# Kernel optimization log

Hardware: AMD Instinct MI355X
Metric: run time of the kernel (lower is better)

Reference implementation:

```python
import math
import jax
import jax.numpy as jnp
from jax import lax

D_MODEL = 2048
BATCH = 4
SEQ = 4096
DEPTH = 2

GRID_W = 64
CTX_LEN = 256
HEAD_DIM = 128
ROPE_BASE = 10000.0
EPS = 1e-6
Q_BLOCK = 128

DIFF_HEADS = 8
DIFF_SUB = HEAD_DIM // 2
SWA_HEADS = 8
SWA_KV_HEADS = 2
SWA_GROUP = SWA_HEADS // SWA_KV_HEADS
WINDOW = 128

DIFF_Q = DIFF_HEADS * 2 * DIFF_SUB
DIFF_V = DIFF_HEADS * HEAD_DIM
SWA_Q = SWA_HEADS * HEAD_DIM
SWA_KV = SWA_KV_HEADS * HEAD_DIM
ATTN_IN = 2 * DIFF_Q + DIFF_V + SWA_Q + 2 * SWA_KV
ATTN_MIX = DIFF_V + SWA_Q

HYENA_ORDER = 2
HYENA_WIDTH = D_MODEL
SHORT_CONV = 3
FILTER_EMB = 33
FILTER_BANDS = (FILTER_EMB - 1) // 2
FILTER_HIDDEN = 64
DECAY_FAST = 0.3
DECAY_SLOW = 1.5
DECAY_TARGET = 1e-2

MOE_GROUPS = 4
MOE_PER_GROUP = 8
MOE_EXPERTS = MOE_GROUPS * MOE_PER_GROUP
MOE_TOPK = 2
MOE_FF = 1024
MOE_BLOCK = 256


def _rms_norm(x, g):
    xf = x.astype(jnp.float32)
    y = xf * lax.rsqrt(jnp.mean(xf * xf, axis=-1, keepdims=True) + EPS)
    return (y * g.astype(jnp.float32)).astype(x.dtype)


def _heads(t, n, d):
    b, l, _ = t.shape
    return t.reshape(b, l, n, d).transpose(0, 2, 1, 3)


def _merge(t):
    b, n, l, d = t.shape
    return t.transpose(0, 2, 1, 3).reshape(b, l, n * d)


def _axial_rope(n_tokens, dim):
    n_rows = n_tokens // GRID_W
    row = jnp.repeat(jnp.arange(n_rows, dtype=jnp.float32), GRID_W)
    col = jnp.tile(jnp.arange(GRID_W, dtype=jnp.float32), n_rows)
    n_freq = dim // 4
    inv = ROPE_BASE ** (-jnp.arange(n_freq, dtype=jnp.float32) / n_freq)
    ang = jnp.concatenate([row[:, None] * inv, col[:, None] * inv], axis=-1)
    return jnp.cos(ang), jnp.sin(ang)


def _apply_rope(x, cos, sin):
    b, h, l, d = x.shape
    xp = x.reshape(b, h, l, d // 2, 2).astype(jnp.float32)
    x0, x1 = xp[..., 0], xp[..., 1]
    out = jnp.stack([x0 * cos - x1 * sin, x0 * sin + x1 * cos], axis=-1)
    return out.reshape(b, h, l, d).astype(x.dtype)


def _diff_attend(q, k, v, lam):
    s = jnp.einsum('bhqd,bhkd->bhqk', q, k).astype(jnp.float32)
    p = jax.nn.softmax(s, axis=-1)
    b, h2, nq, nk = p.shape
    p = p.reshape(b, h2 // 2, 2, nq, nk)
    a = p[:, :, 0] - lam * p[:, :, 1]
    return jnp.einsum('bhqk,bhkd->bhqd', a.astype(v.dtype), v)


def _sink_softmax(s, sink):
    m = jnp.maximum(jnp.max(s, axis=-1, keepdims=True), sink)
    e = jnp.exp(s - m)
    return e / (jnp.sum(e, axis=-1, keepdims=True) + jnp.exp(sink - m))


def _window_attend(q, k, v, kc, vc, sink):
    b, _, n, d = q.shape
    nb = n // Q_BLOCK
    span = Q_BLOCK + 2 * WINDOW
    qb = q.reshape(b, SWA_KV_HEADS, SWA_GROUP, nb, Q_BLOCK, d)
    idx = jnp.arange(nb)[:, None] * Q_BLOCK + jnp.arange(span)[None, :]
    pad = ((0, 0), (0, 0), (WINDOW, WINDOW), (0, 0))
    kb = jnp.pad(k, pad)[:, :, idx]
    vb = jnp.pad(v, pad)[:, :, idx]
    key_pos = idx - WINDOW
    rel = jnp.arange(span)[None, :] - jnp.arange(Q_BLOCK)[:, None]
    band = (rel >= 0) & (rel <= 2 * WINDOW)
    inside = (key_pos >= 0) & (key_pos < n)
    mask = band[None] & inside[:, None, :]
    s_loc = jnp.einsum('bhgnqd,bhnkd->bhgnqk', qb, kb).astype(jnp.float32)
    s_loc = jnp.where(mask, s_loc, -jnp.inf)
    s_ctx = jnp.einsum('bhgnqd,bhkd->bhgnqk', qb, kc).astype(jnp.float32)
    n_ctx = kc.shape[2]
    sk = sink.astype(jnp.float32).reshape(1, SWA_KV_HEADS, SWA_GROUP, 1, 1, 1)
    p = _sink_softmax(jnp.concatenate([s_ctx, s_loc], axis=-1), sk).astype(v.dtype)
    o = (jnp.einsum('bhgnqk,bhkd->bhgnqd', p[..., :n_ctx], vc)
         + jnp.einsum('bhgnqk,bhnkd->bhgnqd', p[..., n_ctx:], vb))
    return o.reshape(b, SWA_HEADS, n, d)


def _attention_mixer(h, hc, layer, ctx_live, w_in, w_out, dq_g, dk_g, lq1, lk1, lq2, lk2, dsub_g, sq_g, sk_g, sink):
    f32 = jnp.float32
    b, n, _ = h.shape
    cuts = [DIFF_Q, 2 * DIFF_Q, 2 * DIFF_Q + DIFF_V, 2 * DIFF_Q + DIFF_V + SWA_Q, 2 * DIFF_Q + DIFF_V + SWA_Q + SWA_KV]
    dq, dk, dv, sq, sk, sv = jnp.split(h @ w_in, cuts, axis=-1)
    cq, ck, cv, csq, csk, csv = jnp.split(hc @ w_in, cuts, axis=-1)
    lam_init = 0.8 - 0.6 * math.exp(-0.3 * layer)
    lam = (jnp.exp(jnp.sum((lq1 * lk1).astype(f32))) - jnp.exp(jnp.sum((lq2 * lk2).astype(f32))) + lam_init)
    sd = DIFF_SUB ** -0.5
    ss = HEAD_DIM ** -0.5
    cos_d, sin_d = _axial_rope(n, DIFF_SUB)
    cos_s, sin_s = _axial_rope(n, HEAD_DIM)

    q = _apply_rope(_rms_norm(_heads(dq, 2 * DIFF_HEADS, DIFF_SUB), dq_g), cos_d, sin_d) * sd
    k = _apply_rope(_rms_norm(_heads(dk, 2 * DIFF_HEADS, DIFF_SUB), dk_g), cos_d, sin_d)
    kc = _rms_norm(_heads(ck, 2 * DIFF_HEADS, DIFF_SUB), dk_g)
    vc = _heads(cv, DIFF_HEADS, HEAD_DIM)
    k_all = jnp.concatenate([kc, k], axis=2)
    v_all = jnp.concatenate([vc, _heads(dv, DIFF_HEADS, HEAD_DIM)], axis=2)
    nb = n // Q_BLOCK
    q_blocks = q.reshape(b, 2 * DIFF_HEADS, nb, Q_BLOCK, DIFF_SUB).transpose(2, 0, 1, 3, 4)
    o = lax.map(lambda qb: _diff_attend(qb, k_all, v_all, lam), q_blocks)
    o = o.transpose(1, 2, 0, 3, 4).reshape(b, DIFF_HEADS, n, HEAD_DIM)
    o_diff = _merge(_rms_norm(o, dsub_g) * (1.0 - lam_init))

    q2 = _apply_rope(_rms_norm(_heads(sq, SWA_HEADS, HEAD_DIM), sq_g), cos_s, sin_s) * ss
    k2 = _apply_rope(_rms_norm(_heads(sk, SWA_KV_HEADS, HEAD_DIM), sk_g), cos_s, sin_s)
    kc2 = _rms_norm(_heads(csk, SWA_KV_HEADS, HEAD_DIM), sk_g)
    vc2 = _heads(csv, SWA_KV_HEADS, HEAD_DIM)
    o_swa = _merge(_window_attend(q2, k2, _heads(sv, SWA_KV_HEADS, HEAD_DIM), kc2, vc2, sink))
    y = jnp.concatenate([o_diff, o_swa], axis=-1) @ w_out
    if not ctx_live:
        return y, None

    qc = _rms_norm(_heads(cq, 2 * DIFF_HEADS, DIFF_SUB), dq_g) * sd
    oc_diff = _merge(_rms_norm(_diff_attend(qc, kc, vc, lam), dsub_g) * (1.0 - lam_init))
    nc = hc.shape[1]
    qc2 = (_rms_norm(_heads(csq, SWA_HEADS, HEAD_DIM), sq_g) * ss).reshape(b, SWA_KV_HEADS, SWA_GROUP, nc, HEAD_DIM)
    sc = jnp.einsum('bhgqd,bhkd->bhgqk', qc2, kc2).astype(f32)
    pc = _sink_softmax(sc, sink.astype(f32).reshape(1, SWA_KV_HEADS, SWA_GROUP, 1, 1))
    oc_swa = jnp.einsum('bhgqk,bhkd->bhgqd', pc.astype(vc2.dtype), vc2).reshape(b, SWA_HEADS, nc, HEAD_DIM)
    yc = jnp.concatenate([oc_diff, _merge(oc_swa)], axis=-1) @ w_out
    return y, yc


def _short_conv(u, w, b):
    half = SHORT_CONV // 2
    n = u.shape[1]
    up = jnp.pad(u, ((0, 0), (half, half), (0, 0)))
    out = b
    for j in range(SHORT_CONV):
        out = out + up[:, j:j + n] * w[j]
    return out


def _hyena_filters(n, w1, b1, f1, w2, b2, f2, w3):
    t = jnp.linspace(0.0, 1.0, n, dtype=jnp.float32)[:, None]
    w = 2.0 * math.pi * jnp.arange(n, dtype=jnp.float32) / n
    f = jnp.linspace(1e-4, FILTER_BANDS - 1, FILTER_BANDS, dtype=jnp.float32)
    z = jnp.concatenate([t, jnp.cos(w[:, None] * f), -jnp.sin(w[:, None] * f)], axis=-1).astype(w1.dtype)
    a = jnp.sin(f1 * (z @ w1 + b1))
    a = jnp.sin(f2 * (a @ w2 + b2))
    hf = (a @ w3).astype(jnp.float32)
    max_decay = math.log(DECAY_TARGET) / DECAY_FAST
    min_decay = math.log(DECAY_TARGET) / DECAY_SLOW
    deltas = jnp.tile(jnp.linspace(min_decay, max_decay, HYENA_WIDTH, dtype=jnp.float32), 2 * HYENA_ORDER)
    hf = hf * jnp.exp(-t * jnp.abs(deltas))
    return hf.reshape(n, HYENA_ORDER, 2, HYENA_WIDTH)


def _long_conv(u, h_fwd, h_bwd, bias):
    n = u.shape[1]
    kern = jnp.concatenate([h_fwd, jnp.zeros_like(h_fwd[:1]), h_bwd[1:][::-1]], axis=0)
    uf = jnp.fft.rfft(u.astype(jnp.float32), n=2 * n, axis=1)
    kf = jnp.fft.rfft(kern, n=2 * n, axis=0)
    y = jnp.fft.irfft(uf * kf[None], n=2 * n, axis=1)[:, :n]
    return (y + u.astype(jnp.float32) * bias.astype(jnp.float32)).astype(u.dtype)


def _hyena_mixer(u, w_in, b_in, conv_w, conv_b, fw1, fb1, ff1, fw2, fb2, ff2, fw3, fbias, w_out, b_out):
    n = u.shape[1]
    z = _short_conv(u @ w_in + b_in, conv_w, conv_b)
    v, x1, x2 = jnp.split(z, 3, axis=-1)
    filt = _hyena_filters(n, fw1, fb1, ff1, fw2, fb2, ff2, fw3)
    y = x1 * _long_conv(v, filt[:, 0, 0], filt[:, 0, 1], fbias[0])
    y = x2 * _long_conv(y, filt[:, 1, 0], filt[:, 1, 1], fbias[1])
    return y @ w_out + b_out


def _expert_dispatch(t, expert, gates, w_gate, w_up, w_down):
    n, d = t.shape
    n_assign = n * MOE_TOPK
    flat = expert.reshape(-1)
    order = jnp.argsort(flat)
    e_sorted = flat[order]
    counts = jnp.bincount(flat, length=MOE_EXPERTS)
    padded = (counts + MOE_BLOCK - 1) // MOE_BLOCK * MOE_BLOCK
    pad_end = jnp.cumsum(padded)
    pad_start = pad_end - padded
    start = jnp.cumsum(counts) - counts
    slot_sorted = pad_start[e_sorted] + jnp.arange(n_assign) - start[e_sorted]
    slot = jnp.zeros_like(slot_sorted).at[order].set(slot_sorted)
    n_blocks = -(-n_assign // MOE_BLOCK) + MOE_EXPERTS
    src = jnp.full((n_blocks * MOE_BLOCK,), n, jnp.int32).at[slot].set(jnp.arange(n_assign, dtype=jnp.int32) // MOE_TOPK)
    xb = jnp.concatenate([t, jnp.zeros((1, d), t.dtype)], axis=0)[src].reshape(n_blocks, MOE_BLOCK, d)
    block_e = jnp.minimum(jnp.searchsorted(pad_end, jnp.arange(n_blocks) * MOE_BLOCK, side='right'), MOE_EXPERTS - 1)

    def expert_block(args):
        xs, e = args
        return (jax.nn.silu(xs @ w_gate[e]) * (xs @ w_up[e])) @ w_down[e]

    yb = lax.map(expert_block, (xb, block_e)).reshape(-1, d)
    y = yb[slot].reshape(n, MOE_TOPK, d)
    return jnp.einsum('nkd,nk->nd', y, gates.astype(y.dtype))


def _hier_moe(h, wg1, bg1, wg2, bg2, w_gate, w_up, w_down):
    shape = h.shape
    t = h.reshape(-1, shape[-1])
    n = t.shape[0]
    p_grp = jax.nn.softmax((t @ wg1).astype(jnp.float32) + bg1.astype(jnp.float32), axis=-1)
# ... rest of the reference not shown
```

## Files before the change

kernel.hip:

```cpp
#include <hip/hip_runtime.h>
#include <stdint.h>
#include <string.h>

#ifndef N_LAUNCH_SPLIT
#define N_LAUNCH_SPLIT 0
#endif

typedef unsigned short u16;
typedef __attribute__((ext_vector_type(8))) short bf16x8;
typedef __attribute__((ext_vector_type(4))) float f32x4;
typedef __attribute__((ext_vector_type(16))) float f32x16;
typedef __attribute__((ext_vector_type(4))) unsigned u32x4;
typedef __attribute__((ext_vector_type(2))) unsigned u32x2;
#define DEV __device__ __forceinline__
#define LAS __attribute__((address_space(3)))

constexpr int DM = 2048, NB = 4, SEQ = 4096, NTOK = NB * SEQ, CTXL = 256;
constexpr int RB = CTXL + SEQ;
constexpr int NROW = NB * RB;
constexpr int AIN = 4608;
constexpr int NEXP = 32, FF = 1024, NSLOT = 40960;
constexpr float EPSN = 1e-6f;
constexpr float LOG2E = 1.4426950408889634f;
constexpr int NTHR = 512, NW = 8;
// ... 494 lines not shown
        u32x4 o;
        o.x = cvt_pk_bf16(s[0 * 65], s[1 * 65]); o.y = cvt_pk_bf16(s[2 * 65], s[3 * 65]); o.z = cvt_pk_bf16(s[4 * 65], s[5 * 65]); o.w = cvt_pk_bf16(s[6 * 65], s[7 * 65]);
        *(u32x4*)(dst + (size_t)rowmap(n0 + n) * KP + k0 + kc) = o;
    }
    __syncthreads();
}
DEV void convert_moe_layer(const Params& p, char* lds, int layer, int tid_) {
    float* tl = (float*)lds;
    const int per_e = 512 + 512 + 512;
    for (int j = blockIdx.x; j < NEXP * per_e; j += gridDim.x) {
        const int e = j / per_e, r = j % per_e;
        const size_t eo = (size_t)layer * NEXP + e;
        if (r < 1024) {
            const int up = r >= 512, rr = r & 511, kt = rr >> 4, nt = rr & 15;
            const float* src = (up ? p.w_up : p.w_gate) + eo * DM * FF;
            conv_tile(src, FF, kt * 64, nt * 64, p.wt_gu + (size_t)e * 2048 * 2048, 2048, [&](int n) { return ((n >> 7) << 8) + (n & 127) + (up ? 128 : 0); }, tl, tid_);
        } else {
            const int rr = r - 1024, kt = rr >> 5, nt = rr & 31;
            conv_tile(p.w_down + eo * FF * DM, DM, kt * 64, nt * 64, p.wt_dn + (size_t)e * 2048 * 1024, 1024, [&](int n) { return n; }, tl, tid_);
        }
    }
}
struct CvtBlk {
    float4 v[8]; u16* dst; unsigned dstride;
    DEV void issue(const float* src, unsigned N, u16* dstm, unsigned KP, unsigned w) {
        const unsigned nb8 = N >> 5, rest = w >> 6, k8 = (w & 7u) | ((rest / nb8) << 3), n4 = ((w >> 3) & 7u) | ((rest % nb8) << 3);
        const float* sp = src + (size_t)(k8 * 8u) * N + n4 * 4u;
        dst = dstm + (size_t)(n4 * 4u) * KP + k8 * 8u; dstride = KP;
#pragma unroll
        for (int j = 0; j < 8; ++j) { const f32x4 q_ = __builtin_nontemporal_load((const f32x4*)(sp + (size_t)j * N)); v[j] = make_float4(q_[0], q_[1], q_[2], q_[3]); }
    }
    DEV void finish() {
        u32x4 o;
        o.x = cvt_pk_bf16(v[0].x, v[1].x); o.y = cvt_pk_bf16(v[2].x, v[3].x); o.z = cvt_pk_bf16(v[4].x, v[5].x); o.w = cvt_pk_bf16(v[6].x, v[7].x); __builtin_nontemporal_store(o, (u32x4*)(dst));
        o.x = cvt_pk_bf16(v[0].y, v[1].y); o.y = cvt_pk_bf16(v[2].y, v[3].y); o.z = cvt_pk_bf16(v[4].y, v[5].y); o.w = cvt_pk_bf16(v[6].y, v[7].y); __builtin_nontemporal_store(o, (u32x4*)(dst + dstride));
        o.x = cvt_pk_bf16(v[0].z, v[1].z); o.y = cvt_pk_bf16(v[2].z, v[3].z); o.z = cvt_pk_bf16(v[4].z, v[5].z); o.w = cvt_pk_bf16(v[6].z, v[7].z); __builtin_nontemporal_store(o, (u32x4*)(dst + 2 * dstride));
        o.x = cvt_pk_bf16(v[0].w, v[1].w); o.y = cvt_pk_bf16(v[2].w, v[3].w); o.z = cvt_pk_bf16(v[4].w, v[5].w); o.w = cvt_pk_bf16(v[6].w, v[7].w); __builtin_nontemporal_store(o, (u32x4*)(dst + 3 * dstride));
    }
};
DEV void cvt_dense_matrix(const float* src, unsigned K, unsigned N, u16* dst, unsigned KP, unsigned gtid, unsigned gstride) {
    const unsigned nblk = (K >> 3) * (N >> 2);
    CvtBlk a, b, c;
    unsigned w = gtid;
#pragma unroll 1
    for (; w + 2 * gstride < nblk; w += 3 * gstride) { a.issue(src, N, dst, KP, w); b.issue(src, N, dst, KP, w + gstride); c.issue(src, N, dst, KP, w + 2 * gstride); a.finish(); b.finish(); c.finish(); }
#pragma unroll 1
    for (; w < nblk; w += gstride) { a.issue(src, N, dst, KP, w); a.finish(); }
}
DEV void convert_dense(const Params& p, char* lds, int tid_) {
    const unsigned gtid = blockIdx.x * NTHR + tid_, gstride = gridDim.x * NTHR;
    cvt_dense_matrix(p.attn_w_in, DM, AIN, p.wt_attn_in, DM, gtid, gstride);
    cvt_dense_matrix(p.attn_w_out, DM, DM, p.wt_attn_out, DM, gtid, gstride);
    cvt_dense_matrix(p.hy_w_in, DM, 6144, p.wt_hy_in, DM, gtid, gstride);
    cvt_dense_matrix(p.hy_w_out, DM, DM, p.wt_hy_out, DM, gtid, gstride);
    cvt_dense_matrix(p.flt_w3, 64, 8192, p.wt_w3, 256, gtid, gstride);
    for (int i = blockIdx.x * NTHR + tid_; i < 8192 * 24; i += gridDim.x * NTHR) {
        const int row = i / 24, ch = i % 24;
        *(u32x4*)(p.wt_w3 + (size_t)row * 256 + 64 + ch * 8) = (u32x4){0u, 0u, 0u, 0u};
    }
}

struct CvtJob {
    float4 v[8]; u16* dst; unsigned dstride;
    DEV void issue(const Params& p, int layer, unsigned id) {
        if (id >= NEXP * 3u * 65536u) id = NEXP * 3u * 65536u - 1u;
        const unsigned me = id >> 16, w = id & 65535u, e = me / 3u, mat = me - 3u * e;
        const size_t eo = (size_t)layer * NEXP + e;
        const float* src; unsigned ldn;
        if (mat < 2u) { const unsigned k8 = (w & 7u) | ((w >> 11) << 3), n4 = ((w >> 3) & 7u) | (((w >> 6) & 31u) << 3), n = n4 * 4u;
            src = (mat ? p.w_up : p.w_gate) + eo * DM * FF + (size_t)(k8 * 8u) * FF + n; ldn = FF;
            dst = p.wt_gu + (size_t)e * 2048 * 2048 + (size_t)(((n >> 7) << 8) + (n & 127u) + (mat ? 128u : 0u)) * 2048 + k8 * 8u; dstride = 2048; }
        else { const unsigned k8 = (w & 7u) | ((w >> 12) << 3), n4 = ((w >> 3) & 7u) | (((w >> 6) & 63u) << 3), n = n4 * 4u;
            src = p.w_down + eo * FF * DM + (size_t)(k8 * 8u) * DM + n; ldn = DM;
            dst = p.wt_dn + (size_t)e * 2048 * 1024 + (size_t)n * 1024 + k8 * 8u; dstride = 1024; }
#pragma unroll
        for (int j = 0; j < 8; ++j) { const f32x4 q_ = __builtin_nontemporal_load((const f32x4*)(src + (size_t)j * ldn)); v[j] = make_float4(q_[0], q_[1], q_[2], q_[3]); }
    }
    DEV void finish() {
        u32x4 o;
        o.x = cvt_pk_bf16(v[0].x, v[1].x); o.y = cvt_pk_bf16(v[2].x, v[3].x); o.z = cvt_pk_bf16(v[4].x, v[5].x); o.w = cvt_pk_bf16(v[6].x, v[7].x); __builtin_nontemporal_store(o, (u32x4*)(dst));
        o.x = cvt_pk_bf16(v[0].y, v[1].y); o.y = cvt_pk_bf16(v[2].y, v[3].y); o.z = cvt_pk_bf16(v[4].y, v[5].y); o.w = cvt_pk_bf16(v[6].y, v[7].y); __builtin_nontemporal_store(o, (u32x4*)(dst + dstride));
        o.x = cvt_pk_bf16(v[0].z, v[1].z); o.y = cvt_pk_bf16(v[2].z, v[3].z); o.z = cvt_pk_bf16(v[4].z, v[5].z); o.w = cvt_pk_bf16(v[6].z, v[7].z); __builtin_nontemporal_store(o, (u32x4*)(dst + 2 * dstride));
        o.x = cvt_pk_bf16(v[0].w, v[1].w); o.y = cvt_pk_bf16(v[2].w, v[3].w); o.z = cvt_pk_bf16(v[4].w, v[5].w); o.w = cvt_pk_bf16(v[6].w, v[7].w); __builtin_nontemporal_store(o, (u32x4*)(dst + 3 * dstride));
    }
};
constexpr unsigned CVT_ROUTE_JOBS0 = 16;
constexpr unsigned CVT_ROUTE_JOBS = 16;
DEV void phase_prologue(const Params& p, char* lds, int tid_) {
    const int t = tid_, lane = t & 63, w = t >> 6;
    const int G = gridDim.x, bid = blockIdx.x;
    if (bid == 0 && t < 64) p.cnt[t] = 0u;
    if (bid == 1 && t < 128) { p.gains[t] = t < 64 ? p.diff_q_g[t] : 0.f; p.gains[128 + t] = t < 64 ? p.diff_k_g[t] : 0.f; p.gains[256 + t] = p.swa_q_g[t]; p.gains[384 + t] = p.swa_k_g[t]; }
    if (bid < 192) {
        float* s = (float*)lds;
        float* part = (float*)(lds + 40960);
        float cv[5 * DM / NTHR];
#pragma unroll
        for (int q = 0; q < 5 * DM / NTHR; ++q) { const int r = q / (DM / NTHR), k = (q % (DM / NTHR)) * NTHR + t; cv[q] = r < 4 ? p.c[r * DM + k] : p.c_ctx[k]; }
#pragma unroll
        for (int q = 0; q < 5 * DM / NTHR; ++q) s[q * NTHR + t] = silu(cv[q]);
        __syncthreads();
        for (int u = bid; u < 192; u += G) {
            const int layer = u / 96, col = (u % 96) * 128 + 2 * lane;
            const float* W = p.ada_w + (size_t)layer * DM * 12288 + col;
            float acc[5][2];
#pragma unroll
            for (int r = 0; r < 5; ++r) { acc[r][0] = 0.f; acc[r][1] = 0.f; }
            const int k0 = w * 256;
            for (int k = k0; k < k0 + 256; k += 16) {
                float2 wv[16];
#pragma unroll
                for (int j = 0; j < 16; ++j) wv[j] = *(const float2*)(W + (size_t)(k + j) * 12288);
#pragma unroll
                for (int j = 0; j < 16; ++j)
#pragma unroll
                    for (int r = 0; r < 5; ++r) { const float sv = s[r * DM + k + j]; acc[r][0] += sv * wv[j].x; acc[r][1] += sv * wv[j].y; }
// ... 478 lines not shown
        float4 v[8]; row_load(xin + (size_t)rr * DM, v, lane);
        u32x2 pa[8], pb[8]; float4 g2[8];
#pragma unroll
        for (int i = 0; i < 8; ++i) { const int c = 4 * lane + 256 * i; pa[i] = *(const u32x2*)(ya + c); pb[i] = *(const u32x2*)(yb + c); g2[i] = *(const float4*)(md + 10240 + c); }
        { const int rn = rr + gridDim.x * NW; if (rn < NTOK) { nga = p.gatev[rn * 2]; ngb = p.gatev[rn * 2 + 1]; nr0 = p.route[2 * rn]; nr1 = p.route[2 * rn + 1]; } }
        __builtin_amdgcn_sched_barrier(0);
#pragma unroll
        for (int i = 0; i < 8; ++i) {
            v[i].x += g2[i].x * (ga * __builtin_bit_cast(float, pa[i].x << 16) + gb * __builtin_bit_cast(float, pb[i].x << 16));
            v[i].y += g2[i].y * (ga * __builtin_bit_cast(float, pa[i].x & 0xffff0000u) + gb * __builtin_bit_cast(float, pb[i].x & 0xffff0000u));
            v[i].z += g2[i].z * (ga * __builtin_bit_cast(float, pa[i].y << 16) + gb * __builtin_bit_cast(float, pb[i].y << 16));
            v[i].w += g2[i].w * (ga * __builtin_bit_cast(float, pa[i].y & 0xffff0000u) + gb * __builtin_bit_cast(float, pb[i].y & 0xffff0000u));
        }
#pragma unroll
        for (int i = 0; i < 8; ++i) *(float4*)(xout + (size_t)rr * DM + 4 * lane + 256 * i) = v[i];
        if (!FINAL) {
            const float* md1 = p.mod + ((size_t)(layer + 1) * 5 + b) * 12288;
            const float rstd = row_rstd(v);
            row_modulate(v, rstd, p.norm1_g + (layer + 1) * DM, md1 + 2048, md1, lane);
            row_store_bf16(p.h + (size_t)rr * DM, v, lane);
        }
    }
}

template <class T> DEV T* uni(T* p) {
    const unsigned long long v = (unsigned long long)p;
    const unsigned lo = __builtin_amdgcn_readfirstlane((unsigned)v), hi = __builtin_amdgcn_readfirstlane((unsigned)(v >> 32));
    typedef T __attribute__((address_space(1))) * GP;
    return (T*)(GP)(((unsigned long long)hi << 32) | lo);
}
template <class T> DEV T ldg(const T* base, unsigned idx) { return *(const T*)((const char*)base + idx * (unsigned)sizeof(T)); }
template <class T> DEV void stg(T* base, unsigned idx, T v) { *(T*)((char*)base + idx * (unsigned)sizeof(T)) = v; }
DEV int tid_opaque(int tl) { int t = tl; asm volatile("" : "+v"(t)); return t; }
DEV float2 cmul(float2 a, float2 b) { return make_float2(a.x * b.x - a.y * b.y, a.x * b.y + a.y * b.x); }
DEV float2 cmulc(float2 a, float2 b) { return make_float2(a.x * b.x + a.y * b.y, a.y * b.x - a.x * b.y); }
DEV int PIX(int i) { return i + (i >> 4); }
constexpr int FA = 4352;
constexpr float cCos16[8] = {1.f, 0.92387953251128674f, 0.70710678118654752f, 0.38268343236508977f, 0.f, -0.38268343236508977f, -0.70710678118654752f, -0.92387953251128674f};
constexpr float cSin16[8] = {0.f, 0.38268343236508977f, 0.70710678118654752f, 0.92387953251128674f, 1.f, 0.92387953251128674f, 0.70710678118654752f, 0.38268343236508977f};
constexpr int brev4(int v) { return ((v & 1) << 3) | ((v & 2) << 1) | ((v & 4) >> 1) | ((v & 8) >> 3); }
template <bool INV> DEV void dft16(float2 (&a)[16]) {
#pragma unroll
    for (int half = 8; half >= 1; half >>= 1) {
#pragma unroll
        for (int blk = 0; blk < 16; blk += 2 * half) {
#pragma unroll
            for (int i = 0; i < half; ++i) {
                const float2 u = a[blk + i], v = a[blk + i + half];
                a[blk + i] = make_float2(u.x + v.x, u.y + v.y);
                const float2 d = make_float2(u.x - v.x, u.y - v.y);
                const int ti = i * (8 / half);
                if (ti == 0) a[blk + i + half] = d;
                else if (ti == 4) a[blk + i + half] = INV ? make_float2(-d.y, d.x) : make_float2(d.y, -d.x);
                else {
                    const float c = cCos16[ti], s = INV ? cSin16[ti] : -cSin16[ti];
                    a[blk + i + half] = make_float2(d.x * c - d.y * s, d.x * s + d.y * c);
                }
            }
        }
    }
    float2 b[16];
#pragma unroll
    for (int k = 0; k < 16; ++k) b[k] = a[brev4(k)];
#pragma unroll
    for (int k = 0; k < 16; ++k) a[k] = b[k];
}
template <bool CONJ> DEV void apply_pows16(float2 (&a)[16], float2 w1) {
    float2 B[4]; B[0] = make_float2(1.f, 0.f); B[1] = w1; B[2] = cmul(w1, w1); B[3] = cmul(B[2], w1);
    const float2 w4 = cmul(B[2], B[2]);
    float2 A = make_float2(1.f, 0.f);
#pragma unroll
    for (int q = 0; q < 4; ++q) {
#pragma unroll
        for (int b = 0; b < 4; ++b) {
            if (q == 0 && b == 0) continue;
            const float2 wk = (q == 0) ? B[b] : (b == 0 ? A : cmul(A, B[b]));
            a[q * 4 + b] = CONJ ? cmulc(a[q * 4 + b], wk) : cmul(a[q * 4 + b], wk);
        }
        A = cmul(A, w4);
    }
}
DEV void twA_load(float2 (&w)[16], const float2* twA, int tl) {
    const int t = tid_opaque(tl);
#pragma unroll
    for (int k = 1; k < 16; ++k) w[k] = ldg(twA, (unsigned)(k * 256 + t));
}
DEV void fA_fwd(float2* X, const float2 (&w)[16], float2 (&a)[16], int tl) {
    const int t = tid_opaque(tl);
    dft16<false>(a);
// ... 47 lines not shown
    for (int m = 0; m < 16; ++m) { stg(ksp, (unsigned)(m * 256 + t), make_float2(a[m].x * scale, a[m].y * scale)); stg(ksp, (unsigned)(4096 + m * 256 + t), make_float2(b[m].x * scale, b[m].y * scale)); }
}
DEV void fC2_mul(float2* X, const float2* ksp, int tl) {
    const int t = tid_opaque(tl);
    float2* Xa = X + 17 * t;
    float2 a[16], b[16];
#pragma unroll
    for (int m = 0; m < 16; ++m) { a[m] = Xa[m]; b[m] = Xa[FA + m]; }
    dft16<false>(a); dft16<false>(b);
#pragma unroll
    for (int m = 0; m < 16; ++m) { a[m] = cmul(a[m], ldg(ksp, (unsigned)(m * 256 + t))); b[m] = cmul(b[m], ldg(ksp, (unsigned)(4096 + m * 256 + t))); }
    dft16<true>(a); dft16<true>(b);
#pragma unroll
    for (int m = 0; m < 16; ++m) { Xa[m] = a[m]; Xa[FA + m] = b[m]; }
}
template <bool MUL> DEV void sconv_fill(float2 (&a)[16], const u16* row  , int zrow, int b0, const float* cw, const float* cb_, int tl) {
    const int t = tid_opaque(tl);
    float w0 = cw[zrow], w1 = cw[6144 + zrow], w2 = cw[12288 + zrow], cb = cb_[zrow];
    const unsigned i0 = (unsigned)(zrow * NTOK + b0 * SEQ + t);
#pragma unroll
    for (int m = 0; m < 16; ++m) {
        const unsigned i = i0 + 256u * m;
        float l0, l1, r0, r1;
        if (m == 0)  { const unsigned o = t > 0 ? 1u : 0u; const float k = t > 0 ? 1.f : 0.f; l0 = k * bf2f(ldg(row, i - o)); l1 = k * bf2f(ldg(row, i + SEQ - o)); }
        else         { l0 = bf2f(ldg(row, i - 1)); l1 = bf2f(ldg(row, i + SEQ - 1)); }
        if (m == 15) { const unsigned o = t < 255 ? 1u : 0u; const float k = t < 255 ? 1.f : 0.f; r0 = k * bf2f(ldg(row, i + o)); r1 = k * bf2f(ldg(row, i + SEQ + o)); }
        else         { r0 = bf2f(ldg(row, i + 1)); r1 = bf2f(ldg(row, i + SEQ + 1)); }
        const float v0 = cb + w0 * l0 + w1 * bf2f(ldg(row, i)) + w2 * r0;
        const float v1 = cb + w0 * l1 + w1 * bf2f(ldg(row, i + SEQ)) + w2 * r1;
        if (MUL) { a[m].x *= v0; a[m].y *= v1; } else a[m] = make_float2(v0, v1);
        if ((m & 3) == 3) __builtin_amdgcn_sched_barrier(0);
    }
}
template <class F> DEV void conv_fwdA(float2* X, const float2* tw, const float2* twA, const float2 (&z)[16], int tl, F&& side_issue) {
    float2 a[16], b[16], w[16];
    const int t = tid_opaque(tl);
    twA_load(w, twA, tl);
#pragma unroll
    for (int m = 0; m < 16; ++m) b[m] = ldg(tw, (unsigned)(t + 256 * m));
    __builtin_amdgcn_sched_barrier(0);
    side_issue();
    __builtin_amdgcn_sched_barrier(0);
#pragma unroll
    for (int m = 0; m < 16; ++m) a[m] = z[m];
    fA_fwd(X, w, a, tl);
#pragma unroll
    for (int m = 0; m < 16; ++m) a[m] = cmul(z[m], b[m]);
    fA_fwd(X + FA, w, a, tl);
}
DEV void conv_invA(const float2* X, const float2* tw, const float2* twA, float2 (&z)[16], int tl) {
    float2 o[16], w[16], wa[16];
    const int t = tid_opaque(tl);
    twA_load(wa, twA, tl);
#pragma unroll
    for (int m = 0; m < 16; ++m) w[m] = ldg(tw, (unsigned)(t + 256 * m));
    fA_inv_read(X, z, tl); fA_inv_read(X + FA, o, tl);
    __builtin_amdgcn_sched_barrier(0);
    fA_inv_math(wa, z);
    fA_inv_math(wa, o);
#pragma unroll
    for (int m = 0; m < 16; ++m) { const float2 r = cmulc(o[m], w[m]); z[m].x += r.x; z[m].y += r.y; }
}
DEV void phase_hy_conv(const Params& p, char* lds, int tid_) {
    const int sub = __builtin_amdgcn_readfirstlane(tid_ >> 8), tl = tid_ & 255;
    float2* X = (float2*)(lds + sub * 69632);
    const u16* zT = uni(p.regB);
    float2* ksp = uni(p.ksp + (size_t)(blockIdx.x * 2 + sub) * 2 * 8192);
    const float2* tw = uni(p.tw); const float2* twA = tw + 8192;
    float2* twB = (float2*)(lds + LDS_TAB);
    if (tid_ < 256) twB[tid_] = tw[12288 + tid_];
    __syncthreads();
    const unsigned gtid = blockIdx.x * NTHR + tid_, gstride = gridDim.x * NTHR, njobs = (NEXP * 3u * 65536u + gstride - 1u) / gstride;
    unsigned jn = 0u;
    CvtJob cj;
#define CJ_ISSUE() do { if (jn < njobs) cj.issue(p, 1, jn * gstride + gtid); } while (0)
#define CJ_FINISH() do { if (jn < njobs) { cj.finish(); ++jn; } } while (0)
#pragma unroll 1
    for (int c = blockIdx.x * 2 + sub; c < DM; c += gridDim.x * 2) {
        const float dl = fabsf(-3.0701134573253946f + (-15.350567286626973f + 3.0701134573253946f) * (float)c / 2047.f) * (1.f / (float)(SEQ - 1));
#pragma unroll 1
        for (int o = 0; o < 2; ++o) {
            const unsigned hfo = (unsigned)((o * 4096 + c) * SEQ), hbo = (unsigned)((o * 4096 + 2048 + c) * SEQ);
            const float bias = p.hy_bias[o * DM + c];
            CJ_ISSUE();
            __syncthreads();
            {
                const int t = tid_opaque(tl);
                u16 lv[16], hv[16];
#pragma unroll
                for (int m = 0; m < 16; ++m) {
                    const int n = t + 256 * m;
                    const int nb = n == 0 ? 1 : SEQ - n;
                    lv[m] = ((const u16*)p.filtT)[hfo + (unsigned)n]; hv[m] = ((const u16*)p.filtT)[hbo + (unsigned)nb];
                }
                float sm[16], df[16];
#pragma unroll
                for (int m = 0; m < 16; ++m) {
                    const int n = t + 256 * m;
                    const int nb = n == 0 ? 1 : SEQ - n;
                    const float lo = bf2f(lv[m]) * __expf(-(float)n * dl) + (n == 0 ? bias : 0.f);
                    const float hi = (n == 0 ? 0.f : 1.f) * (bf2f(hv[m]) * __expf(-(float)nb * dl));
                    sm[m] = lo + hi; df[m] = lo - hi;
                }
                float2 a[16], wa[16];
                twA_load(wa, twA, tl);
#pragma unroll
                for (int m = 0; m < 16; ++m) a[m] = make_float2(sm[m], 0.f);
                fA_fwd(X, wa, a, tl);
#pragma unroll
                for (int m = 0; m < 16; ++m) { const float2 w = ldg(tw, (unsigned)(t + 256 * m)); a[m] = make_float2(df[m] * w.x, df[m] * w.y); }
                fA_fwd(X + FA, wa, a, tl);
            }
            __syncthreads();
            CJ_FINISH(); CJ_ISSUE();
            fB2<false>(X, twB, tl);
            asm volatile("s_waitcnt lgkmcnt(0)" ::: "memory"); __builtin_amdgcn_wave_barrier(); __builtin_amdgcn_sched_barrier(0);
            fC2_store(X, ksp + o * 8192, 1.f / 8192.f, tl);
            CJ_FINISH();
        }
#pragma unroll 1
        for (int pr = 0; pr < 2; ++pr) {
            const int b0 = 2 * pr;
            float2 z[16];
            sconv_fill<false>(z, zT, c, b0, p.hy_conv_w, p.hy_conv_b, tl);
            __syncthreads();
#pragma unroll 1
            for (int o = 0; o < 2; ++o) {
                conv_fwdA(X, tw, twA, z, tl, [&]() { CJ_ISSUE(); });
                __syncthreads();
                CJ_FINISH(); CJ_ISSUE();
                fB2<false>(X, twB, tl);
                asm volatile("s_waitcnt lgkmcnt(0)" ::: "memory"); __builtin_amdgcn_wave_barrier(); __builtin_amdgcn_sched_barrier(0);
                fC2_mul(X, ksp + o * 8192, tl);
                asm volatile("s_waitcnt lgkmcnt(0)" ::: "memory"); __builtin_amdgcn_wave_barrier(); __builtin_amdgcn_sched_barrier(0);
                fB2<true>(X, twB, tl);
                __syncthreads();
                CJ_FINISH();
                conv_invA(X, tw, twA, z, tl);
                sconv_fill<true>(z, zT, (o + 1) * 2048 + c, b0, p.hy_conv_w, p.hy_conv_b, tl);
            }
            const int t = tid_opaque(tl);
            u16* y2T = (u16*)p.regC;
#pragma unroll
            for (int m = 0; m < 16; ++m) { y2T[(unsigned)(c * NTOK + b0 * SEQ + t + 256 * m)] = f2bf(z[m].x); y2T[(unsigned)(c * NTOK + b0 * SEQ + SEQ + t + 256 * m)] = f2bf(z[m].y); }
        }
        __syncthreads();
    }
#pragma unroll 1
    while (jn < njobs) { CJ_ISSUE(); CJ_FINISH(); }
#undef CJ_ISSUE
#undef CJ_FINISH
}
DEV void phase_transpose_y2(const Params& p, char* lds, int tid_) {
    const u16* src = (const u16*)p.regC; u16* dst = (u16*)p.regC + (size_t)DM * NTOK;
    u16* tl = (u16*)lds;
    const int t = tid_;
    auto tload = [&](int j) -> u32x4 { const int ct = j & 31, tt = j >> 5, r = t >> 3, ch = (t & 7) * 8; return *(const u32x4*)(src + (size_t)(ct * 64 + r) * NTOK + tt * 64 + ch); };
    u32x4 nxt = tload(blockIdx.x);
    for (int j = blockIdx.x; j < 32 * 256; j += gridDim.x) {
        const int ct = j & 31, tt = j >> 5;
        { const int r = t >> 3, ch = (t & 7) * 8;
          *(u32x4*)(tl + r * 72 + ch) = nxt; }
        if (j + (int)gridDim.x < 32 * 256) nxt = tload(j + gridDim.x);
        __syncthreads();
        { const int r = t >> 3, ch = (t & 7) * 8;
          u16 v[8];
#pragma unroll
          for (int k = 0; k < 8; ++k) v[k] = tl[(ch + k) * 72 + r];
          u32x4 o; o.x = v[0] | ((unsigned)v[1] << 16); o.y = v[2] | ((unsigned)v[3] << 16); o.z = v[4] | ((unsigned)v[5] << 16); o.w = v[6] | ((unsigned)v[7] << 16);
          *(u32x4*)(dst + (size_t)(tt * 64 + r) * DM + ct * 64 + ch) = o; }
        __syncthreads();
    }
}

__global__ void __launch_bounds__(NTHR, 2) mega(Params p_) {
    extern __shared__ __attribute__((aligned(16))) char lds[];
    LAS unsigned char* ldsl = (LAS unsigned char*)lds;
    uint4* xbw = (uint4*)(lds + LDS_BYTES - 16);
    const int widx_ = __builtin_amdgcn_readfirstlane(threadIdx.x >> 6);
    const int ph_lo = p_.ph_lo, ph_hi = p_.ph_hi;
    const bool multi = (ph_hi - ph_lo) > 1;
    XcdBarrier bar;
    bar.bar = p_.bar; bar.x = 0; bar.st = (volatile LAS unsigned*)xbw;
    if (multi) {
        if (threadIdx.x == 0) *xbw = make_uint4(0u, 0u, 0u, 0u);
        __syncthreads();
        bar = xcd_barrier_post(p_.bar, (volatile LAS unsigned*)xbw);
    }
#ifndef ONLY_PHASE
#define ONLY_PHASE -1
#endif
#define PH(n, ...) if ((ONLY_PHASE < 0 || ONLY_PHASE == (n)) && ph_lo <= (n) && (n) < ph_hi) { \
        const __attribute__((address_space(4))) char* kp_ = (const __attribute__((address_space(4))) char*)__builtin_amdgcn_kernarg_segment_ptr(); asm volatile("" : "+s"(kp_)); \
        const Params& p = *(const Params*)kp_; const int tid_ = widx_ * 64 + (int)__builtin_amdgcn_mbcnt_hi(~0u, __builtin_amdgcn_mbcnt_lo(~0u, 0u)); __VA_ARGS__; if ((n) + 1 < ph_hi) xcd_barrier(bar, tid_); }
    PH(0,  phase_prologue(p, lds, tid_))
    PH(1,  { phase_norm1_l0(p, tid_); pg8::StaticOrder S; S.init(p.wt_w3, p.a2p, 8192, SEQ, 256); EpiBf16Store E{(u16*)p.filtT, SEQ, nullptr}; pg8::gemm_phase<false>(ldsl, 256, S, E, tid_); })
    PH(2,  { pg8::StaticOrder S; S.init(p.h, p.wt_attn_in, NROW, AIN, DM); EpiQKNorm E{p.regB, p.gains, (float*)(lds + 131072), (char*)p.regA}; pg8::gemm_phase<false>(ldsl, DM, S, E, tid_); })
    PH(4,  phase_attention(p, lds, tid_))
    PH(6,  { pg8::StaticOrder S; S.init(p.attn_out, p.wt_attn_out, NTOK, DM, DM); EpiResid E{p.x, p.x1, p.mod + 4096, nullptr}; pg8::gemm_phase<false>(ldsl, DM, S, E, tid_); })
    PH(7,  phase_norm2_route(p, lds, 0, p.x1, tid_))
    PH(9,  { const int* tab = moe_tables(p, lds, 0, tid_); pg8::MoeOrder S; S.init(p.h2, DM, p.wt_gu, (size_t)2048 * 2048, tab, p.inv); EpiMoe1 E{p.act}; pg8::gemm_phase<true>(ldsl, DM, S, E, tid_); })
    PH(10, { const int* tab = moe_tables(p, lds, 0, tid_); pg8::MoeOrder S; S.init(p.act, FF, p.wt_dn, (size_t)2048 * 1024, tab, nullptr); EpiBf16Store E{(u16*)p.regA + (size_t)NSLOT * DM, DM, nullptr}; pg8::gemm_phase<false>(ldsl, FF, S, E, tid_); })
    PH(11, phase_combine<false>(p, lds, 0, p.x1, p.x2, tid_))
    PH(12, { pg8::StaticOrder S; S.init(p.wt_hy_in, p.h, 6144, NTOK, DM); EpiBf16Store E{p.regB, NTOK, p.hy_b_in}; pg8::gemm_phase<false>(ldsl, DM, S, E, tid_); })
    PH(13, phase_hy_conv(p, lds, tid_))
    PH(14, phase_transpose_y2(p, lds, tid_))
    PH(15, { pg8::StaticOrder S; S.init((u16*)p.regC + (size_t)DM * NTOK, p.wt_hy_out, NTOK, DM, DM); EpiResid E{p.x2, p.x1, p.mod + (size_t)5 * 12288 + 4096, p.hy_b_out}; pg8::gemm_phase<false>(ldsl, DM, S, E, tid_); })
    PH(16, phase_norm2_route(p, lds, 1, p.x1, tid_))
    PH(18, { const int* tab = moe_tables(p, lds, 1, tid_); pg8::MoeOrder S; S.init(p.h2, DM, p.wt_gu, (size_t)2048 * 2048, tab, p.inv); EpiMoe1 E{p.act}; pg8::gemm_phase<true>(ldsl, DM, S, E, tid_); })
    PH(19, { const int* tab = moe_tables(p, lds, 1, tid_); pg8::MoeOrder S; S.init(p.act, FF, p.wt_dn, (size_t)2048 * 1024, tab, nullptr); EpiBf16Store E{(u16*)p.regA + (size_t)NSLOT * DM, DM, nullptr}; pg8::gemm_phase<false>(ldsl, FF, S, E, tid_); })
    PH(20, (phase_combine<true>(p, lds, 1, p.x1, p.out, tid_)))
}

extern "C" void kernel_launch(void* const* d_in, const int* in_sizes, int n_in, void* d_out, int out_size, void* d_ws, size_t ws_size, hipStream_t stream) {
    static int grid = 0;
    if (!grid) {
        int dev = 0, cus = 0, per_cu = 0;
        (void)hipGetDevice(&dev);
        (void)hipDeviceGetAttribute(&cus, hipDeviceAttributeMultiprocessorCount, dev);
        (void)hipFuncSetAttribute((const void*)mega, hipFuncAttributeMaxDynamicSharedMemorySize, LDS_BYTES);
        (void)hipOccupancyMaxActiveBlocksPerMultiprocessor(&per_cu, mega, NTHR, LDS_BYTES);
        if (per_cu > 1) per_cu = 1;
        if (per_cu < 1) per_cu = 1;
        grid = cus * per_cu;
    }
    Params p; memset(&p, 0, sizeof(p));
    const float* const* in = (const float* const*)d_in;
// ... 53 lines not shown
```

Measured before the change: 3.933 ms.

## Restructure Hyena conv inverse FFT twiddles and overlap short-conv loads

The inverse conv pass now derives its twiddles on the fly by repeated complex multiplication from a single loaded value, instead of loading 16-entry twiddle arrays. It also issues the short-convolution row loads as a side task inside the inverse FFT and applies them afterwards. Separately, compiler barriers (sbrk, fresh lane-id recomputation via macros) are added to limit register live ranges and rematerialisation. The weight-conversion stores become plain stores instead of nontemporal ones. The aim is lower register pressure and memory latency in the conv phase, at some risk of extra ALU work and small numerical drift from chained twiddle products.

```diff
diff --git a/kernel.hip b/kernel.hip
--- a/kernel.hip
+++ b/kernel.hip
@@ -550,10 +550,10 @@
     }
     DEV void finish() {
         u32x4 o;
-        o.x = cvt_pk_bf16(v[0].x, v[1].x); o.y = cvt_pk_bf16(v[2].x, v[3].x); o.z = cvt_pk_bf16(v[4].x, v[5].x); o.w = cvt_pk_bf16(v[6].x, v[7].x); __builtin_nontemporal_store(o, (u32x4*)(dst));
-        o.x = cvt_pk_bf16(v[0].y, v[1].y); o.y = cvt_pk_bf16(v[2].y, v[3].y); o.z = cvt_pk_bf16(v[4].y, v[5].y); o.w = cvt_pk_bf16(v[6].y, v[7].y); __builtin_nontemporal_store(o, (u32x4*)(dst + dstride));
-        o.x = cvt_pk_bf16(v[0].z, v[1].z); o.y = cvt_pk_bf16(v[2].z, v[3].z); o.z = cvt_pk_bf16(v[4].z, v[5].z); o.w = cvt_pk_bf16(v[6].z, v[7].z); __builtin_nontemporal_store(o, (u32x4*)(dst + 2 * dstride));
-        o.x = cvt_pk_bf16(v[0].w, v[1].w); o.y = cvt_pk_bf16(v[2].w, v[3].w); o.z = cvt_pk_bf16(v[4].w, v[5].w); o.w = cvt_pk_bf16(v[6].w, v[7].w); __builtin_nontemporal_store(o, (u32x4*)(dst + 3 * dstride));
+        o.x = cvt_pk_bf16(v[0].x, v[1].x); o.y = cvt_pk_bf16(v[2].x, v[3].x); o.z = cvt_pk_bf16(v[4].x, v[5].x); o.w = cvt_pk_bf16(v[6].x, v[7].x); *(u32x4*)(dst) = o;
+        o.x = cvt_pk_bf16(v[0].y, v[1].y); o.y = cvt_pk_bf16(v[2].y, v[3].y); o.z = cvt_pk_bf16(v[4].y, v[5].y); o.w = cvt_pk_bf16(v[6].y, v[7].y); *(u32x4*)(dst + dstride) = o;
+        o.x = cvt_pk_bf16(v[0].z, v[1].z); o.y = cvt_pk_bf16(v[2].z, v[3].z); o.z = cvt_pk_bf16(v[4].z, v[5].z); o.w = cvt_pk_bf16(v[6].z, v[7].z); *(u32x4*)(dst + 2 * dstride) = o;
+        o.x = cvt_pk_bf16(v[0].w, v[1].w); o.y = cvt_pk_bf16(v[2].w, v[3].w); o.z = cvt_pk_bf16(v[4].w, v[5].w); o.w = cvt_pk_bf16(v[6].w, v[7].w); *(u32x4*)(dst + 3 * dstride) = o;
     }
 };
 DEV void cvt_dense_matrix(const float* src, unsigned K, unsigned N, u16* dst, unsigned KP, unsigned gtid, unsigned gstride) {
@@ -596,10 +596,10 @@
     }
     DEV void finish() {
         u32x4 o;
-        o.x = cvt_pk_bf16(v[0].x, v[1].x); o.y = cvt_pk_bf16(v[2].x, v[3].x); o.z = cvt_pk_bf16(v[4].x, v[5].x); o.w = cvt_pk_bf16(v[6].x, v[7].x); __builtin_nontemporal_store(o, (u32x4*)(dst));
-        o.x = cvt_pk_bf16(v[0].y, v[1].y); o.y = cvt_pk_bf16(v[2].y, v[3].y); o.z = cvt_pk_bf16(v[4].y, v[5].y); o.w = cvt_pk_bf16(v[6].y, v[7].y); __builtin_nontemporal_store(o, (u32x4*)(dst + dstride));
-        o.x = cvt_pk_bf16(v[0].z, v[1].z); o.y = cvt_pk_bf16(v[2].z, v[3].z); o.z = cvt_pk_bf16(v[4].z, v[5].z); o.w = cvt_pk_bf16(v[6].z, v[7].z); __builtin_nontemporal_store(o, (u32x4*)(dst + 2 * dstride));
-        o.x = cvt_pk_bf16(v[0].w, v[1].w); o.y = cvt_pk_bf16(v[2].w, v[3].w); o.z = cvt_pk_bf16(v[4].w, v[5].w); o.w = cvt_pk_bf16(v[6].w, v[7].w); __builtin_nontemporal_store(o, (u32x4*)(dst + 3 * dstride));
+        o.x = cvt_pk_bf16(v[0].x, v[1].x); o.y = cvt_pk_bf16(v[2].x, v[3].x); o.z = cvt_pk_bf16(v[4].x, v[5].x); o.w = cvt_pk_bf16(v[6].x, v[7].x); *(u32x4*)(dst) = o;
+        o.x = cvt_pk_bf16(v[0].y, v[1].y); o.y = cvt_pk_bf16(v[2].y, v[3].y); o.z = cvt_pk_bf16(v[4].y, v[5].y); o.w = cvt_pk_bf16(v[6].y, v[7].y); *(u32x4*)(dst + dstride) = o;
+        o.x = cvt_pk_bf16(v[0].z, v[1].z); o.y = cvt_pk_bf16(v[2].z, v[3].z); o.z = cvt_pk_bf16(v[4].z, v[5].z); o.w = cvt_pk_bf16(v[6].z, v[7].z); *(u32x4*)(dst + 2 * dstride) = o;
+        o.x = cvt_pk_bf16(v[0].w, v[1].w); o.y = cvt_pk_bf16(v[2].w, v[3].w); o.z = cvt_pk_bf16(v[4].w, v[5].w); o.w = cvt_pk_bf16(v[6].w, v[7].w); *(u32x4*)(dst + 3 * dstride) = o;
     }
 };
 constexpr unsigned CVT_ROUTE_JOBS0 = 16;
@@ -1144,8 +1144,9 @@
 template <class T> DEV T ldg(const T* base, unsigned idx) { return *(const T*)((const char*)base + idx * (unsigned)sizeof(T)); }
 template <class T> DEV void stg(T* base, unsigned idx, T v) { *(T*)((char*)base + idx * (unsigned)sizeof(T)) = v; }
 DEV int tid_opaque(int tl) { int t = tl; asm volatile("" : "+v"(t)); return t; }
-DEV float2 cmul(float2 a, float2 b) { return make_float2(a.x * b.x - a.y * b.y, a.x * b.y + a.y * b.x); }
-DEV float2 cmulc(float2 a, float2 b) { return make_float2(a.x * b.x + a.y * b.y, a.y * b.x - a.x * b.y); }
+DEV float sbrk(float v) { asm("" : "+v"(v)); return v; }
+DEV float2 cmul(float2 a, float2 b) { return make_float2(sbrk(a.x * b.x - a.y * b.y), sbrk(a.x * b.y + a.y * b.x)); }
+DEV float2 cmulc(float2 a, float2 b) { return make_float2(sbrk(a.x * b.x + a.y * b.y), sbrk(a.y * b.x - a.x * b.y)); }
 DEV int PIX(int i) { return i + (i >> 4); }
 constexpr int FA = 4352;
 constexpr float cCos16[8] = {1.f, 0.92387953251128674f, 0.70710678118654752f, 0.38268343236508977f, 0.f, -0.38268343236508977f, -0.70710678118654752f, -0.92387953251128674f};
@@ -1159,14 +1160,14 @@
 #pragma unroll
             for (int i = 0; i < half; ++i) {
                 const float2 u = a[blk + i], v = a[blk + i + half];
-                a[blk + i] = make_float2(u.x + v.x, u.y + v.y);
-                const float2 d = make_float2(u.x - v.x, u.y - v.y);
+                a[blk + i] = make_float2(sbrk(u.x + v.x), sbrk(u.y + v.y));
+                const float2 d = make_float2(sbrk(u.x - v.x), sbrk(u.y - v.y));
                 const int ti = i * (8 / half);
                 if (ti == 0) a[blk + i + half] = d;
                 else if (ti == 4) a[blk + i + half] = INV ? make_float2(-d.y, d.x) : make_float2(d.y, -d.x);
                 else {
                     const float c = cCos16[ti], s = INV ? cSin16[ti] : -cSin16[ti];
-                    a[blk + i + half] = make_float2(d.x * c - d.y * s, d.x * s + d.y * c);
+                    a[blk + i + half] = make_float2(sbrk(d.x * c - d.y * s), sbrk(d.x * s + d.y * c));
                 }
             }
         }
@@ -1280,6 +1281,30 @@
         if ((m & 3) == 3) __builtin_amdgcn_sched_barrier(0);
     }
 }
+struct SconvRows { unsigned l[16], c[16], r[16]; };
+DEV void sconv_load(SconvRows& q, const u16* row, int zrow, int b0, int tl) {
+    const int t = tid_opaque(tl);
+    const unsigned i0 = (unsigned)(zrow * NTOK + b0 * SEQ + t);
+#pragma unroll
+    for (int m = 0; m < 16; ++m) {
+        const unsigned i = i0 + 256u * m;
+        const unsigned ol = (m == 0) ? (t > 0 ? 1u : 0u) : 1u, orr = (m == 15) ? (t < 255 ? 1u : 0u) : 1u;
+        q.l[m] = (unsigned)ldg(row, i - ol)  | ((unsigned)ldg(row, i + SEQ - ol) << 16);
+        q.c[m] = (unsigned)ldg(row, i)       | ((unsigned)ldg(row, i + SEQ) << 16);
+        q.r[m] = (unsigned)ldg(row, i + orr) | ((unsigned)ldg(row, i + SEQ + orr) << 16);
+    }
+}
+DEV void sconv_apply_mul(float2 (&a)[16], const SconvRows& q, int zrow, const float* cw, const float* cb_, int tl) {
+    const int t = tid_opaque(tl);
+    const float w0 = cw[zrow], w1 = cw[6144 + zrow], w2 = cw[12288 + zrow], cb = cb_[zrow];
+#pragma unroll
+    for (int m = 0; m < 16; ++m) {
+        const float kl = (m == 0) ? (t > 0 ? 1.f : 0.f) : 1.f, kr = (m == 15) ? (t < 255 ? 1.f : 0.f) : 1.f;
+        const float v0 = cb + w0 * (kl * __builtin_bit_cast(float, q.l[m] << 16)) + w1 * __builtin_bit_cast(float, q.c[m] << 16) + w2 * (kr * __builtin_bit_cast(float, q.r[m] << 16));
+        const float v1 = cb + w0 * (kl * __builtin_bit_cast(float, q.l[m] & 0xffff0000u)) + w1 * __builtin_bit_cast(float, q.c[m] & 0xffff0000u) + w2 * (kr * __builtin_bit_cast(float, q.r[m] & 0xffff0000u));
+        a[m].x *= v0; a[m].y *= v1;
+    }
+}
 template <class F> DEV void conv_fwdA(float2* X, const float2* tw, const float2* twA, const float2 (&z)[16], int tl, F&& side_issue) {
     float2 a[16], b[16], w[16];
     const int t = tid_opaque(tl);
@@ -1296,21 +1321,31 @@
     for (int m = 0; m < 16; ++m) a[m] = cmul(z[m], b[m]);
     fA_fwd(X + FA, w, a, tl);
 }
-DEV void conv_invA(const float2* X, const float2* tw, const float2* twA, float2 (&z)[16], int tl) {
-    float2 o[16], w[16], wa[16];
+template <class F> DEV void conv_invA(const float2* X, const float2* tw, const float2* twA, float2 (&z)[16], int tl, F&& side_issue) {
+    float2 o[16];
     const int t = tid_opaque(tl);
-    twA_load(wa, twA, tl);
-#pragma unroll
-    for (int m = 0; m < 16; ++m) w[m] = ldg(tw, (unsigned)(t + 256 * m));
+    float2 w1 = ldg(twA, (unsigned)(256 + t));
+    const float2 wb = ldg(tw, (unsigned)t);
     fA_inv_read(X, z, tl); fA_inv_read(X + FA, o, tl);
     __builtin_amdgcn_sched_barrier(0);
-    fA_inv_math(wa, z);
-    fA_inv_math(wa, o);
-#pragma unroll
-    for (int m = 0; m < 16; ++m) { const float2 r = cmulc(o[m], w[m]); z[m].x += r.x; z[m].y += r.y; }
-}
+    side_issue();
+    asm volatile("" : "+v"(w1.x), "+v"(w1.y));
+    {
+        float2 wk = w1;
+#pragma unroll
+        for (int k = 1; k < 16; ++k) { z[k] = cmulc(z[k], wk); o[k] = cmulc(o[k], wk); if (k < 15) wk = cmul(wk, w1); }
+    }
+    dft16<true>(z); dft16<true>(o);
+#pragma unroll
+    for (int m = 0; m < 16; ++m) {
+        constexpr float c32[16] = {1.0f, 0.9807852804032304f, 0.9238795325112867f, 0.8314696123025452f, 0.7071067811865476f, 0.5555702330196023f, 0.38268343236508984f, 0.19509032201612833f, 0.00000000000000006123f, -0.1950903220161282f, -0.3826834323650897f, -0.555570233019602f, -0.7071067811865475f, -0.8314696123025453f, -0.9238795325112867f, -0.9807852804032304f}, s32[16] = {0.0f, 0.19509032201612825f, 0.3826834323650898f, 0.5555702330196022f, 0.7071067811865475f, 0.8314696123025452f, 0.9238795325112867f, 0.9807852804032304f, 1.0f, 0.9807852804032304f, 0.9238795325112867f, 0.8314696123025455f, 0.7071067811865476f, 0.5555702330196022f, 0.3826834323650899f, 0.1950903220161286f};
+        const float2 wm = cmul(wb, make_float2(c32[m], -s32[m])); const float2 r = cmulc(o[m], wm); z[m].x += r.x; z[m].y += r.y; }
+}
+DEV int conv_lane_fresh() { unsigned z = 0u; asm volatile("" : "+v"(z)); return (int)__builtin_amdgcn_mbcnt_hi(~0u, __builtin_amdgcn_mbcnt_lo(~0u, z)); }
 DEV void phase_hy_conv(const Params& p, char* lds, int tid_) {
-    const int sub = __builtin_amdgcn_readfirstlane(tid_ >> 8), tl = tid_ & 255;
+    const int wv_ = __builtin_amdgcn_readfirstlane(tid_ >> 6), sub = wv_ >> 2;
+#define CONV_LANE() conv_lane_fresh()
+#define tl ((wv_ & 3) * 64 + CONV_LANE())
     float2* X = (float2*)(lds + sub * 69632);
     const u16* zT = uni(p.regB);
     float2* ksp = uni(p.ksp + (size_t)(blockIdx.x * 2 + sub) * 2 * 8192);
@@ -1318,7 +1353,8 @@
     float2* twB = (float2*)(lds + LDS_TAB);
     if (tid_ < 256) twB[tid_] = tw[12288 + tid_];
     __syncthreads();
-    const unsigned gtid = blockIdx.x * NTHR + tid_, gstride = gridDim.x * NTHR, njobs = (NEXP * 3u * 65536u + gstride - 1u) / gstride;
+    const unsigned gstride = gridDim.x * NTHR, njobs = (NEXP * 3u * 65536u + gstride - 1u) / gstride;
+#define gtid ((unsigned)(blockIdx.x * NTHR + wv_ * 64 + CONV_LANE()))
     unsigned jn = 0u;
     CvtJob cj;
 #define CJ_ISSUE() do { if (jn < njobs) cj.issue(p, 1, jn * gstride + gtid); } while (0)
@@ -1384,8 +1420,10 @@
                 fB2<true>(X, twB, tl);
                 __syncthreads();
                 CJ_FINISH();
-                conv_invA(X, tw, twA, z, tl);
-                sconv_fill<true>(z, zT, (o + 1) * 2048 + c, b0, p.hy_conv_w, p.hy_conv_b, tl);
+                SconvRows sq;
+                conv_invA(X, tw, twA, z, tl, [&]() { sconv_load(sq, zT, (o + 1) * 2048 + c, b0, tl); });
+                __builtin_amdgcn_sched_barrier(0);
+                sconv_apply_mul(z, sq, (o + 1) * 2048 + c, p.hy_conv_w, p.hy_conv_b, tl);
             }
             const int t = tid_opaque(tl);
             u16* y2T = (u16*)p.regC;
@@ -1394,10 +1432,17 @@
         }
         __syncthreads();
     }
+    {
+        const Params* pp = &p; asm volatile("" : "+s"(pp));
+        const Params& p = *pp;
 #pragma unroll 1
-    while (jn < njobs) { CJ_ISSUE(); CJ_FINISH(); }
+        while (jn < njobs) { CJ_ISSUE(); CJ_FINISH(); }
+    }
 #undef CJ_ISSUE
 #undef CJ_FINISH
+#undef gtid
+#undef tl
+#undef CONV_LANE
 }
 DEV void phase_transpose_y2(const Params& p, char* lds, int tid_) {
     const u16* src = (const u16*)p.regC; u16* dst = (u16*)p.regC + (size_t)DM * NTOK;
@@ -1440,7 +1485,7 @@
 #endif
 #define PH(n, ...) if ((ONLY_PHASE < 0 || ONLY_PHASE == (n)) && ph_lo <= (n) && (n) < ph_hi) { \
         const __attribute__((address_space(4))) char* kp_ = (const __attribute__((address_space(4))) char*)__builtin_amdgcn_kernarg_segment_ptr(); asm volatile("" : "+s"(kp_)); \
-        const Params& p = *(const Params*)kp_; const int tid_ = widx_ * 64 + (int)__builtin_amdgcn_mbcnt_hi(~0u, __builtin_amdgcn_mbcnt_lo(~0u, 0u)); __VA_ARGS__; if ((n) + 1 < ph_hi) xcd_barrier(bar, tid_); }
+        const Params& p = *(const Params*)kp_; const int tid_ = widx_ * 64 + (int)__builtin_amdgcn_mbcnt_hi(~0u, __builtin_amdgcn_mbcnt_lo(~0u, 0u)); __VA_ARGS__; if ((n) + 1 < ph_hi) xcd_barrier(bar, widx_ * 64 + conv_lane_fresh()); }
     PH(0,  phase_prologue(p, lds, tid_))
     PH(1,  { phase_norm1_l0(p, tid_); pg8::StaticOrder S; S.init(p.wt_w3, p.a2p, 8192, SEQ, 256); EpiBf16Store E{(u16*)p.filtT, SEQ, nullptr}; pg8::gemm_phase<false>(ldsl, 256, S, E, tid_); })
     PH(2,  { pg8::StaticOrder S; S.init(p.h, p.wt_attn_in, NROW, AIN, DM); EpiQKNorm E{p.regB, p.gains, (float*)(lds + 131072), (char*)p.regA}; pg8::gemm_phase<false>(ldsl, DM, S, E, tid_); })
```

After: 3.862 ms, median of 2. No clear change (-1.8%).
